# Optimization experiments

Measured on AMD Instinct MI355X. Metric: run time of the kernel, lower is better.

Reference implementation:

```python
import jax, jax.numpy as jnp
from jax import lax

D_MODEL = 2048
BATCH = 2
SEQ = 4096
DEPTH = 1
DEC_BATCH = 32
DEC_SEQ = 1
PAST_LEN = 16384

HEAD_DIM = 64
N_Q_HEADS = 16
N_KV_HEADS = 4
Q_PER_KV = N_Q_HEADS // N_KV_HEADS
D_ATTN = N_Q_HEADS * HEAD_DIM
D_KV = N_KV_HEADS * HEAD_DIM
WINDOW = 128
ATTN_BLOCK = 128
ROPE_THETA = 10000.0
D_RNN = 1024
N_RNN_BLOCKS = 16
RNN_BLOCK = D_RNN // N_RNN_BLOCKS
CONV_WIDTH = 4
LRU_C = 8.0
D_FF = 5632
N_MOD = 9
EPS = 1e-6
D_IN = D_ATTN + 2 * D_KV + 2 * D_RNN + 2 * D_MODEL
SPLITS = (D_ATTN, D_ATTN + D_KV, D_ATTN + 2 * D_KV, D_ATTN + 2 * D_KV + D_RNN,
          D_ATTN + 2 * D_KV + 2 * D_RNN, D_ATTN + 2 * D_KV + 2 * D_RNN + D_MODEL)


def rmsnorm(x, g):
    xf = x.astype(jnp.float32)
    y = xf * lax.rsqrt(jnp.mean(xf * xf, axis=-1, keepdims=True) + EPS)
    return (y * g.astype(jnp.float32)).astype(x.dtype)


def modulate(x, g, shift, scale):
    return rmsnorm(x, g) * (1 + scale) + shift


def swiglu(x, w1, w3, w2):
    return (jax.nn.silu(x @ w1) * (x @ w3)) @ w2


def rope(x, pos):
    half = HEAD_DIM // 2
    inv = ROPE_THETA ** (-jnp.arange(half, dtype=jnp.float32) * 2.0 / HEAD_DIM)
    ang = pos.astype(jnp.float32)[:, None] * inv[None, :]
    cos = jnp.cos(ang)[:, None, :]
    sin = jnp.sin(ang)[:, None, :]
    xf = x.astype(jnp.float32)
    x1, x2 = xf[..., :half], xf[..., half:]
    return jnp.concatenate([x1 * cos - x2 * sin, x2 * cos + x1 * sin], axis=-1).astype(x.dtype)


def sink_softmax(s, sinks):
    sk = sinks.astype(jnp.float32).reshape(N_KV_HEADS, Q_PER_KV, 1, 1)
    m = jnp.maximum(jnp.max(s, axis=-1, keepdims=True), sk)
    p = jnp.exp(s - m)
    return p / (jnp.sum(p, axis=-1, keepdims=True) + jnp.exp(sk - m))


def window_attn_prompt(q, k, v, sinks):
    B, S = q.shape[0], q.shape[1]
    nb = S // ATTN_BLOCK
    qb = q.reshape(B, nb, ATTN_BLOCK, N_KV_HEADS, Q_PER_KV, HEAD_DIM)
    kb = k.reshape(B, nb, ATTN_BLOCK, N_KV_HEADS, HEAD_DIM)
    vb = v.reshape(B, nb, ATTN_BLOCK, N_KV_HEADS, HEAD_DIM)
    pad = ((0, 0), (1, 0), (0, 0), (0, 0), (0, 0))
    kk = jnp.concatenate([jnp.pad(kb[:, :-1], pad), kb], axis=2)
    vv = jnp.concatenate([jnp.pad(vb[:, :-1], pad), vb], axis=2)
    i = jnp.arange(ATTN_BLOCK)[:, None]
    j = jnp.arange(2 * ATTN_BLOCK)[None, :]
    rel = ATTN_BLOCK + i - j
    band = (rel >= 0) & (rel < WINDOW)
    blk = jnp.arange(nb)[:, None, None]
    mask = band[None] & ((blk > 0) | (j[None] >= ATTN_BLOCK))
    s = jnp.einsum('bnqkgd,bnjkd->bnkgqj', qb, kk).astype(jnp.float32) * (HEAD_DIM ** -0.5)
    s = jnp.where(mask[None, :, None, None], s, -jnp.inf)
    p = sink_softmax(s, sinks).astype(v.dtype)
    o = jnp.einsum('bnkgqj,bnjkd->bnqkgd', p, vv)
    return o.reshape(B, S, D_ATTN)


def window_attn_sample(q, k_new, v_new, k_buf, v_buf, sinks):
    DB, T = q.shape[0], q.shape[1]
    kk = jnp.concatenate([k_buf, k_new], axis=1)
    vv = jnp.concatenate([v_buf, v_new], axis=1)
    nbuf = k_buf.shape[1]
    qpos = PAST_LEN + jnp.arange(T)
    kpos = jnp.concatenate([PAST_LEN - nbuf + jnp.arange(nbuf), PAST_LEN + jnp.arange(T)])
    rel = qpos[:, None] - kpos[None, :]
    mask = (rel >= 0) & (rel < WINDOW)
    qg = q.reshape(DB, T, N_KV_HEADS, Q_PER_KV, HEAD_DIM)
    s = jnp.einsum('btkgd,bjkd->bkgtj', qg, kk).astype(jnp.float32) * (HEAD_DIM ** -0.5)
    s = jnp.where(mask[None, None, None], s, -jnp.inf)
    p = sink_softmax(s, sinks).astype(v_new.dtype)
    o = jnp.einsum('bkgtj,bjkd->btkgd', p, vv)
    return o.reshape(DB, T, D_ATTN)


def causal_conv(x, buf, w, b):
    T = x.shape[1]
    xp = jnp.concatenate([buf, x], axis=1)
    y = b
    for t in range(CONV_WIDTH):
        y = y + xp[:, t:t + T] * w[t]
    return y, xp[:, -(CONV_WIDTH - 1):]


def rglru(x, h0, w_rg, b_rg, w_ig, b_ig, lam):
    B, T, _ = x.shape
    xb = x.reshape(B, T, N_RNN_BLOCKS, RNN_BLOCK)
    r = jax.nn.sigmoid(jnp.einsum('bthi,hij->bthj', xb, w_rg).reshape(B, T, D_RNN) + b_rg)
    ig = jax.nn.sigmoid(jnp.einsum('bthi,hij->bthj', xb, w_ig).reshape(B, T, D_RNN) + b_ig)
    log_a = -LRU_C * r.astype(jnp.float32) * jax.nn.softplus(-lam.astype(jnp.float32))
    a = jnp.exp(log_a)
    u = jnp.sqrt(-jnp.expm1(2.0 * log_a)) * (ig * x).astype(jnp.float32)
    u = u.at[:, 0].add(a[:, 0] * h0.astype(jnp.float32))

    def combine(e, l):
        return e[0] * l[0], l[0] * e[1] + l[1]

    _, h = lax.associative_scan(combine, (a, u), axis=1)
    h = h.astype(x.dtype)
    return h, h[:, -1]


def trunk_layer(x, c, pos, conv_buf, h0, k_buf, v_buf, prompt, p):
    mod = jax.nn.silu(c) @ p['w_ada'] + p['b_ada']
    sh1, sc1, ga1, shm, scm, gam, sh2, sc2, ga2 = jnp.split(mod[:, None, :], N_MOD, axis=-1)
    x = x + 0.5 * ga1 * swiglu(modulate(x, p['g_norm_ffn1'], sh1, sc1), p['ffn1_w1'], p['ffn1_w3'], p['ffn1_w2'])
    h = modulate(x, p['g_norm_mix'], shm, scm)
    z = h @ p['w_in']
    q, k, v, rx, rg, g_att, g_rnn = jnp.split(z, SPLITS, axis=-1)
    B, T = x.shape[0], x.shape[1]
    q = rope(rmsnorm(q.reshape(B, T, N_Q_HEADS, HEAD_DIM), p['g_q']), pos)
    k = rope(rmsnorm(k.reshape(B, T, N_KV_HEADS, HEAD_DIM), p['g_k']), pos)
    v = v.reshape(B, T, N_KV_HEADS, HEAD_DIM)
    if prompt:
        o_att = window_attn_prompt(q, k, v, p['sinks'])
        k_state, v_state = k[:, -WINDOW:], v[:, -WINDOW:]
    else:
        o_att = window_attn_sample(q, k, v, k_buf, v_buf, p['sinks'])
        k_state, v_state = k, v
    xc, conv_state = causal_conv(rx, conv_buf, p['conv_w'], p['conv_b'])
    hr, h_last = rglru(xc, h0, p['w_rg'], p['b_rg'], p['w_ig'], p['b_ig'], p['lru_lambda'])
    o_rnn = hr * jax.nn.gelu(rg)
    mix = jax.nn.sigmoid(g_att) * (o_att @ p['w_pa']) + jax.nn.sigmoid(g_rnn) * (o_rnn @ p['w_pr'])
    x = x + gam * (mix @ p['w_out'])
    x = x + 0.5 * ga2 * swiglu(modulate(x, p['g_norm_ffn2'], sh2, sc2), p['ffn2_w1'], p['ffn2_w3'], p['ffn2_w2'])
    return x, k_state, v_state, h_last, conv_state


def setup_inputs(seed: int = 0) -> dict:
    key = jax.random.key(seed)
    ks = jax.random.split(key, 40)
    f32 = jnp.float32

    def nrm(k, shape, scale):
        return jax.random.normal(k, shape, f32) * scale

    a = jax.random.uniform(ks[30], (DEPTH, D_RNN), f32, minval=0.9, maxval=0.999)
    s = a ** 0.125
    lru_lambda = jnp.log(s) - jnp.log1p(-s)
    return {
        'x_prompt': nrm(ks[0], (BATCH, SEQ, D_MODEL), 1.0),
        'x_sample': nrm(ks[1], (DEC_BATCH, DEC_SEQ, D_MODEL), 1.0),
        'c_prompt': nrm(ks[2], (BATCH, D_MODEL), 1.0),
        'c_sample': nrm(ks[3], (DEC_BATCH, D_MODEL), 1.0),
        'cache_k': nrm(ks[4], (DEPTH, DEC_BATCH, WINDOW, N_KV_HEADS, HEAD_DIM), 1.0),
        'cache_v': nrm(ks[5], (DEPTH, DEC_BATCH, WINDOW, N_KV_HEADS, HEAD_DIM), 1.0),
        'state_h': nrm(ks[6], (DEPTH, DEC_BATCH, D_RNN), 0.5),
        'state_conv': nrm(ks[7], (DEPTH, DEC_BATCH, CONV_WIDTH - 1, D_RNN), 1.0),
        'w_ada': nrm(ks[8], (DEPTH, D_MODEL, N_MOD * D_MODEL), D_MODEL ** -0.5),
        'b_ada': nrm(ks[9], (DEPTH, N_MOD * D_MODEL), 0.02),
        'g_norm_ffn1': 1.0 + nrm(ks[10], (DEPTH, D_MODEL), 0.02),
        'g_norm_mix': 1.0 + nrm(ks[11], (DEPTH, D_MODEL), 0.02),
        'g_norm_ffn2': 1.0 + nrm(ks[12], (DEPTH, D_MODEL), 0.02),
        'ffn1_w1': nrm(ks[13], (DEPTH, D_MODEL, D_FF), D_MODEL ** -0.5),
        'ffn1_w3': nrm(ks[14], (DEPTH, D_MODEL, D_FF), D_MODEL ** -0.5),
        'ffn1_w2': nrm(ks[15], (DEPTH, D_FF, D_MODEL), D_FF ** -0.5),
        'ffn2_w1': nrm(ks[16], (DEPTH, D_MODEL, D_FF), D_MODEL ** -0.5),
        'ffn2_w3': nrm(ks[17], (DEPTH, D_MODEL, D_FF), D_MODEL ** -0.5),
        'ffn2_w2': nrm(ks[18], (DEPTH, D_FF, D_MODEL), D_FF ** -0.5),
        'w_in': nrm(ks[19], (DEPTH, D_MODEL, D_IN), D_MODEL ** -0.5),
        'g_q': 1.0 + nrm(ks[20], (DEPTH, HEAD_DIM), 0.02),
        'g_k': 1.0 + nrm(ks[21], (DEPTH, HEAD_DIM), 0.02),
        'sinks': nrm(ks[22], (DEPTH, N_Q_HEADS), 0.5),
        'conv_w': nrm(ks[23], (DEPTH, CONV_WIDTH, D_RNN), CONV_WIDTH ** -0.5),
        'conv_b': nrm(ks[24], (DEPTH, D_RNN), 0.02),
        'w_rg': nrm(ks[25], (DEPTH, N_RNN_BLOCKS, RNN_BLOCK, RNN_BLOCK), RNN_BLOCK ** -0.5),
        'b_rg': nrm(ks[26], (DEPTH, D_RNN), 0.02),
        'w_ig': nrm(ks[27], (DEPTH, N_RNN_BLOCKS, RNN_BLOCK, RNN_BLOCK), RNN_BLOCK ** -0.5),
        'b_ig': nrm(ks[28], (DEPTH, D_RNN), 0.02),
        'lru_lambda': lru_lambda,
        'w_pa': nrm(ks[31], (DEPTH, D_ATTN, D_MODEL), D_ATTN ** -0.5),
        'w_pr': nrm(ks[32], (DEPTH, D_RNN, D_MODEL), D_RNN ** -0.5),
        'w_out': nrm(ks[33], (DEPTH, D_MODEL, D_MODEL), D_MODEL ** -0.5),
    }
# ... rest of the reference not shown
```

## Files before the change

kernel.hip:

```cpp
#include <hip/hip_runtime.h>
#include <hip/hip_cooperative_groups.h>
#include <cstdio>
#include <cstdint>
#include <cmath>
namespace pg8 {
#define PG8_LAS __attribute__((address_space(3)))
typedef unsigned short bf16_t;
typedef short bf16x8 __attribute__((ext_vector_type(8)));
typedef float f32x4 __attribute__((ext_vector_type(4)));
typedef unsigned u32x4 __attribute__((ext_vector_type(4)));
constexpr int BM = 256, BK = 64, HALF = 128, HTB = HALF * BK * 2  , STAGE_BYTES = 8 * HTB, NXCD = 8, WGM = 8;

__host__ __device__ __forceinline__ int lds_byte(int r, int c) { const int st = (r >> 4) * 2 + (c >> 5), rr = r & 15, cc = c & 31, ob = rr * 64 + cc * 2; return st * 1024 + (ob ^ (((ob >> 9) & 1) << 5)); }
__host__ __device__ __forceinline__ void stage_rc(int b, int& R, int& C) { const int st = b / 1024, sb = b % 1024, swz = sb ^ (((sb >> 9) & 1) << 5); R = (st >> 1) * 16 + swz / 64; C = (st & 1) * 32 + (swz % 64) / 2; }
__host__ __device__ __forceinline__ int perm32(int rho) { const int n = rho >> 4, i = rho & 15; return 8 * (i >> 2) + 4 * n + (i & 3); }

struct Unit { int pm, pn; };
struct Gemm { const bf16_t* A; const bf16_t* Bt; int M, N, K; };

struct StaticOrder {
    int nM, nN, nwg, G, c;
    __host__ __device__ void init(int M, int N, int G_, int c_) { nM = M / BM; nN = N / BM; nwg = nM * nN; G = G_; c = c_; }
    __host__ __device__ bool next(int i, Unit& u) const {
        const long L = (long)i * G + c; if (L >= nwg) return false;
// ... 427 lines not shown
#pragma unroll
    for (int i = 0; i < 2; ++i) { const int m = SG_M(i), c = 32 * item + (lane & 31); out[(size_t)m * DM + c] = base[(size_t)m * DM + c] + gs * gate[(size_t)(2 + m) * MODW + c] * o[0][i]; }
}
__device__ __forceinline__ void sg_z(const bf16* XN, const bf16* Win, bf16* ZB, int item, LAS float* red, int wave, int lane) {
    const int nrow[1] = {32 * item}; f32x16 acc[1]; float o[1][2];
    sgemm_acc<1>(XN + (size_t)MPROMPT * DM, DM, Win, DM, nrow, acc, wave, lane); sgemm_reduce<1>(acc, red, o, wave, lane);
#pragma unroll
    for (int i = 0; i < 2; ++i) { const int m = SG_M(i); ZB[(size_t)(MPROMPT + m) * DIN + 32 * item + (lane & 31)] = (bf16)(pk2(o[0][i], 0.f) & 0xffffu); }
}
__device__ __forceinline__ void sg_mix(const bf16* OATT, const bf16* ORNN, const bf16* Wpa, const bf16* Wpr, const bf16* ZB, bf16* MIX, int item, LAS float* red, int wave, int lane) {
    const int nrow[1] = {32 * item}; f32x16 acc[1]; float oa[1][2], orr[1][2];
    sgemm_acc<1>(OATT + (size_t)MPROMPT * DATT, DATT, Wpa, DATT, nrow, acc, wave, lane); sgemm_reduce<1>(acc, red, oa, wave, lane);
    sgemm_acc<1>(ORNN + (size_t)MPROMPT * DRNN, DRNN, Wpr, DRNN, nrow, acc, wave, lane); sgemm_reduce<1>(acc, red, orr, wave, lane);
#pragma unroll
    for (int i = 0; i < 2; ++i) { const int m = SG_M(i), c = 32 * item + (lane & 31); const bf16* zr = ZB + (size_t)(MPROMPT + m) * DIN;
        MIX[(size_t)(MPROMPT + m) * DM + c] = (bf16)(pk2(fsig(bf1(zr[ZGA + c])) * oa[0][i] + fsig(bf1(zr[ZGR + c])) * orr[0][i], 0.f) & 0xffffu); }
}
template <int XORD> __device__ __forceinline__ void norm_rope_row(const bf16* rowp, int hh, const float* g, const float* rp, float scale, float (&o)[4][8]) {
    float v[4][8]; float ss = 0.f;
#pragma unroll
    for (int ks = 0; ks < 4; ++ks) { const v4u w = *(const v4u*)(rowp + 8 * hh + 16 * ks);
        v[ks][0] = bflo(w.x); v[ks][1] = bfhi(w.x); v[ks][2] = bflo(w.y); v[ks][3] = bfhi(w.y); v[ks][4] = bflo(w.z); v[ks][5] = bfhi(w.z); v[ks][6] = bflo(w.w); v[ks][7] = bfhi(w.w);
#pragma unroll
        for (int e = 0; e < 8; ++e) ss += v[ks][e] * v[ks][e]; }
    ss += __shfl_xor(ss, XORD);
    const float rstd = rsqrtf(ss * (1.f / 64.f) + EPSN);
#pragma unroll
    for (int ks = 0; ks < 2; ++ks) { const int d0 = 8 * hh + 16 * ks;
        const f32x4 g0 = *(const f32x4*)(g + d0), g1 = *(const f32x4*)(g + d0 + 4), h0 = *(const f32x4*)(g + d0 + 32), h1 = *(const f32x4*)(g + d0 + 36);
        const f32x4 c0 = *(const f32x4*)(rp + d0), c1 = *(const f32x4*)(rp + d0 + 4), s0 = *(const f32x4*)(rp + 32 + d0), s1 = *(const f32x4*)(rp + 36 + d0);
#pragma unroll
        for (int e = 0; e < 8; ++e) { const float ga = e < 4 ? g0[e & 3] : g1[e & 3], gb = e < 4 ? h0[e & 3] : h1[e & 3], cc = e < 4 ? c0[e & 3] : c1[e & 3], sn = e < 4 ? s0[e & 3] : s1[e & 3];
            const float x1 = v[ks][e] * rstd * ga, x2 = v[ks + 2][e] * rstd * gb;
            o[ks][e] = (x1 * cc - x2 * sn) * scale; o[ks + 2][e] = (x2 * cc + x1 * sn) * scale; } }
}
constexpr int KS_STRIDE = 144, VT_STRIDE = 520, KS_BYTES = 256 * KS_STRIDE, VT_BYTES = 64 * VT_STRIDE;
__device__ __forceinline__ void attn_item(const Args& A, LAS unsigned char* lds, int b, int blk, int kvh, int tid, int wave, int lane) {
    unsigned char* ws = A.ws; const bf16* Z = (const bf16*)(ws + WS_HZ); const float* rope = (const float*)(ws + WS_ROPE); bf16* OATT = (bf16*)(ws + WS_OATT);
    LAS unsigned char* Ks = lds; LAS unsigned char* Vt = lds + KS_BYTES;
    {
        const int key = tid >> 1, hh = tid & 1, t = blk * 128 - 128 + key;
        if (t >= 0) {
            const bf16* zr = Z + (size_t)(b * SEQ + t) * DIN;
            float o[4][8]; norm_rope_row<1>(zr + ZK + kvh * 64, hh, A.in[21], rope + (size_t)t * 64, 1.f, o);
#pragma unroll
            for (int ks = 0; ks < 4; ++ks) *(LAS bf16x8*)(Ks + key * KS_STRIDE + (8 * hh + 16 * ks) * 2) = pack8(o[ks]);
            v4u vv[4];
#pragma unroll
            for (int i = 0; i < 4; ++i) vv[i] = *(const v4u*)(zr + ZV + kvh * 64 + 32 * hh + 8 * i);
#pragma unroll
            for (int i = 0; i < 4; ++i) { const unsigned wv[4] = {vv[i].x, vv[i].y, vv[i].z, vv[i].w};
#pragma unroll
                for (int e = 0; e < 4; ++e) { const int d = 32 * hh + 8 * i + 2 * e;
                    *(LAS bf16*)(Vt + d * VT_STRIDE + key * 2) = (bf16)(wv[e] & 0xffffu); *(LAS bf16*)(Vt + (d + 1) * VT_STRIDE + key * 2) = (bf16)(wv[e] >> 16); } }
            if (blk == SEQ / 128 - 1 && key >= 128) {
                float* kp = A.out + O_KP + ((size_t)(b * 128 + key - 128) * 4 + kvh) * 64; float* vp = A.out + O_VP + ((size_t)(b * 128 + key - 128) * 4 + kvh) * 64;
#pragma unroll
                for (int ks = 0; ks < 4; ++ks) { *(f32x4*)(kp + 8 * hh + 16 * ks) = (f32x4){o[ks][0], o[ks][1], o[ks][2], o[ks][3]}; *(f32x4*)(kp + 8 * hh + 16 * ks + 4) = (f32x4){o[ks][4], o[ks][5], o[ks][6], o[ks][7]}; }
#pragma unroll
                for (int i = 0; i < 4; ++i) { *(f32x4*)(vp + 32 * hh + 8 * i) = (f32x4){bflo(vv[i].x), bfhi(vv[i].x), bflo(vv[i].y), bfhi(vv[i].y)}; *(f32x4*)(vp + 32 * hh + 8 * i + 4) = (f32x4){bflo(vv[i].z), bfhi(vv[i].z), bflo(vv[i].w), bfhi(vv[i].w)}; }
            }
        } else {
#pragma unroll
            for (int ks = 0; ks < 4; ++ks) *(LAS v4u*)(Ks + key * KS_STRIDE + (8 * hh + 16 * ks) * 2) = (v4u){0u, 0u, 0u, 0u};
#pragma unroll
            for (int d = 0; d < 32; ++d) *(LAS bf16*)(Vt + (32 * hh + d) * VT_STRIDE + key * 2) = (bf16)0;
        }
    }
    __syncthreads();
    const int g = wave >> 1, head = kvh * 4 + g, hh = lane >> 5, l31 = lane & 31;
    const float sink = A.in[22][head];
#pragma unroll 1
    for (int qt = 0; qt < 2; ++qt) {
        const int i0 = (wave & 1) * 64 + 32 * qt, qi = i0 + l31, t = blk * 128 + qi; const size_t row = (size_t)b * SEQ + t;
        bf16x8 qf[4];
        { float o[4][8]; norm_rope_row<32>(Z + row * DIN + ZQ + head * 64, hh, A.in[20], rope + (size_t)t * 64, 0.125f, o);
#pragma unroll
          for (int ks = 0; ks < 4; ++ks) qf[ks] = pack8(o[ks]); }
        const int kt0 = i0 >> 5;
        f32x16 s[5];
#pragma unroll
        for (int kk = 0; kk < 5; ++kk) {
#pragma unroll
            for (int r = 0; r < 16; ++r) s[kk][r] = 0.f;
#pragma unroll
            for (int ks = 0; ks < 4; ++ks) { const bf16x8 kf = *(const LAS bf16x8*)(Ks + (32 * (kt0 + kk) + l31) * KS_STRIDE + (8 * hh + 16 * ks) * 2); s[kk] = MFMA32(kf, qf[ks], s[kk]); } }
        float mx = sink;
#pragma unroll
        for (int kk = 0; kk < 5; ++kk)
#pragma unroll
            for (int r = 0; r < 16; ++r) { const int j = 32 * (kt0 + kk) + 8 * (r >> 2) + 4 * hh + (r & 3); const bool ok = (j > qi) && (j <= qi + 128) && (blk > 0 || j >= 128);
                s[kk][r] = ok ? s[kk][r] : -INFINITY; mx = fmaxf(mx, s[kk][r]); }
        mx = fmaxf(mx, __shfl_xor(mx, 32));
        float l = 0.f;
#pragma unroll
        for (int kk = 0; kk < 5; ++kk)
#pragma unroll
            for (int r = 0; r < 16; ++r) { const float p = fexp(s[kk][r] - mx); s[kk][r] = p; l += p; }
        l += __shfl_xor(l, 32);
        const float inv = 1.f / (l + fexp(sink - mx));
        f32x16 oacc[2];
#pragma unroll
        for (int dt = 0; dt < 2; ++dt)
#pragma unroll
            for (int r = 0; r < 16; ++r) oacc[dt][r] = 0.f;
#pragma unroll
        for (int kk = 0; kk < 5; ++kk)
#pragma unroll
            for (int s2 = 0; s2 < 2; ++s2) { float pv[8];
#pragma unroll
                for (int e = 0; e < 8; ++e) pv[e] = s[kk][8 * s2 + e];
                const bf16x8 pf = pack8(pv);
#pragma unroll
                for (int dt = 0; dt < 2; ++dt) { const LAS unsigned char* vp = Vt + (32 * dt + l31) * VT_STRIDE + (32 * (kt0 + kk) + 16 * s2 + 4 * hh) * 2;
                    const v2u lo = *(const LAS v2u*)vp, hi = *(const LAS v2u*)(vp + 16); const v4u a4 = (v4u){lo.x, lo.y, hi.x, hi.y};
                    oacc[dt] = MFMA32(__builtin_bit_cast(bf16x8, a4), pf, oacc[dt]); } }
        bf16* op = OATT + row * DATT + head * 64;
#pragma unroll
        for (int dt = 0; dt < 2; ++dt)
#pragma unroll
            for (int g4 = 0; g4 < 4; ++g4) *(v2u*)(op + 32 * dt + 8 * g4 + 4 * hh) = (v2u){pk2(oacc[dt][4 * g4] * inv, oacc[dt][4 * g4 + 1] * inv), pk2(oacc[dt][4 * g4 + 2] * inv, oacc[dt][4 * g4 + 3] * inv)};
    }
    __syncthreads();
}
__device__ __forceinline__ void attn_sample_item(const Args& A, LAS float* wl  , int bs, int head, int lane) {
    unsigned char* ws = A.ws; const bf16* Z = (const bf16*)(ws + WS_HZ); const float* rp = (const float*)(ws + WS_ROPE) + (size_t)4096 * 64; bf16* OATT = (bf16*)(ws + WS_OATT);
    const int kvh = head >> 2, d = lane, f = d & 31; const size_t row = MPROMPT + bs;
    const bf16* zr = Z + row * DIN;
    const float cs = rp[f], sn = rp[32 + f];
    float q = bf1(zr[ZQ + head * 64 + d]); { const float rstd = rsqrtf(wave_sum(q * q) * (1.f / 64.f) + EPSN); q = q * rstd * A.in[20][d]; const float qo = __shfl_xor(q, 32); q = (d < 32 ? q * cs - qo * sn : q * cs + qo * sn) * 0.125f; }
    float kn = bf1(zr[ZK + kvh * 64 + d]); { const float rstd = rsqrtf(wave_sum(kn * kn) * (1.f / 64.f) + EPSN); kn = kn * rstd * A.in[21][d]; const float ko = __shfl_xor(kn, 32); kn = d < 32 ? kn * cs - ko * sn : kn * cs + ko * sn; }
    const float vn = bf1(zr[ZV + kvh * 64 + d]);
    if ((head & 3) == 0) { A.out[O_KS + ((size_t)bs * 4 + kvh) * 64 + d] = kn; A.out[O_VS + ((size_t)bs * 4 + kvh) * 64 + d] = vn; }
    const float snew = wave_sum(q * kn);
    wl[d] = q; LDS_WAIT();
    const float* ck = A.in[4] + (size_t)bs * 128 * 256 + kvh * 64; const float* cv = A.in[5] + (size_t)bs * 128 * 256 + kvh * 64;
    float s0 = 0.f, s1 = 0.f;
    { const float* k0 = ck + (size_t)lane * 256; const float* k1 = ck + (size_t)(lane + 64) * 256;
#pragma unroll
      for (int i = 0; i < 16; ++i) { const f32x4 qv = *(const LAS f32x4*)(wl + 4 * i), a = *(const f32x4*)(k0 + 4 * i), c = *(const f32x4*)(k1 + 4 * i);
          s0 += (qv.x * a.x + qv.y * a.y) + (qv.z * a.z + qv.w * a.w); s1 += (qv.x * c.x + qv.y * c.y) + (qv.z * c.z + qv.w * c.w); } }
    if (lane == 0) s0 = snew;
    const float sink = A.in[22][head];
    const float mx = fmaxf(wave_max(fmaxf(s0, s1)), sink);
    const float p0 = fexp(s0 - mx), p1 = fexp(s1 - mx);
    const float inv = 1.f / (wave_sum(p0 + p1) + fexp(sink - mx));
    wl[64 + lane] = p0; wl[128 + lane] = p1; LDS_WAIT();
    float o = wl[64] * vn;
#pragma unroll 8
    for (int j = 1; j < 128; ++j) o += wl[64 + j] * cv[(size_t)j * 256 + d];
    OATT[row * DATT + head * 64 + d] = (bf16)(pk2(o * inv, 0.f) & 0xffffu);
    LDS_WAIT();
}
template <bool FINAL> __device__ __forceinline__ void rnn_item(const Args& A, LAS float* xcs  , int b, int c, int wave, int lane) {
    unsigned char* ws = A.ws; const bf16* Z = (const bf16*)(ws + WS_HZ); bf16* ORNN = (bf16*)(ws + WS_ORNN); float* CA = (float*)(ws + WS_CA); float* CH = (float*)(ws + WS_CH);
    const int hh = lane >> 5, l31 = lane & 31, t00 = c * TCHUNK;
#pragma unroll 1
    for (int hb2 = 0; hb2 < 2; ++hb2) {
        const int hb = 2 * wave + hb2, ch = hb * 64 + lane;
        {
            const float cw0 = A.in[23][ch], cw1 = A.in[23][DRNN + ch], cw2 = A.in[23][2 * DRNN + ch], cw3 = A.in[23][3 * DRNN + ch], cb = A.in[24][ch];
            const bf16* zc = Z + (size_t)b * SEQ * DIN + ZRX + ch;
            float x3 = t00 >= 3 ? bf1(zc[(size_t)(t00 - 3) * DIN]) : 0.f, x2 = t00 >= 2 ? bf1(zc[(size_t)(t00 - 2) * DIN]) : 0.f, x1 = t00 >= 1 ? bf1(zc[(size_t)(t00 - 1) * DIN]) : 0.f;
#pragma unroll 8
            for (int k = 0; k < TCHUNK; ++k) { const float x0 = bf1(zc[(size_t)(t00 + k) * DIN]); xcs[k * 65 + lane] = cb + cw3 * x0 + cw2 * x1 + cw1 * x2 + cw0 * x3; x3 = x2; x2 = x1; x1 = x0; }
            if (FINAL && c == NCHUNK - 1) { A.out[O_CP + ((size_t)b * 3 + 0) * DRNN + ch] = x3; A.out[O_CP + ((size_t)b * 3 + 1) * DRNN + ch] = x2; A.out[O_CP + ((size_t)b * 3 + 2) * DRNN + ch] = x1; }
        }
        LDS_WAIT();
#pragma unroll 1
        for (int nt = 0; nt < 2; ++nt) {
            const int j = hb * 64 + 32 * nt + l31;
            bf16x8 wf[2][4];
#pragma unroll
            for (int gt = 0; gt < 2; ++gt) { const float* wg = A.in[gt == 0 ? 25 : 27] + (size_t)hb * 4096 + 32 * nt + l31;
#pragma unroll
                for (int ks = 0; ks < 4; ++ks) { float v[8];
#pragma unroll
                    for (int e = 0; e < 8; ++e) v[e] = wg[(8 * hh + 16 * ks + e) * 64];
                    wf[gt][ks] = pack8(v); } }
            const float brg = A.in[26][j], big = A.in[28][j], sp = log1pf(expf(-A.in[29][j]));
            float H = 0.f, Ap = 1.f;
            if (FINAL) { for (int cc = 0; cc < c; ++cc) { const size_t o = ((size_t)b * NCHUNK + cc) * DRNN + j; H = CA[o] * H + CH[o]; } }
#pragma unroll 1
            for (int tt = 0; tt < 2; ++tt) {
                const int t0 = t00 + 32 * tt;
                f32x16 ar, ai;
#pragma unroll
                for (int r = 0; r < 16; ++r) { ar[r] = 0.f; ai[r] = 0.f; }
#pragma unroll
                for (int ks = 0; ks < 4; ++ks) { float v[8];
#pragma unroll
                    for (int e = 0; e < 8; ++e) v[e] = xcs[(32 * tt + l31) * 65 + 8 * hh + 16 * ks + e];
                    const bf16x8 af = pack8(v); ar = MFMA32(af, wf[0][ks], ar); ai = MFMA32(af, wf[1][ks], ai); }
                float rgv[16];
                if (FINAL) {
#pragma unroll
                    for (int r = 0; r < 16; ++r) { const int tk = 8 * (r >> 2) + 4 * hh + (r & 3); rgv[r] = bf1(Z[((size_t)b * SEQ + t0 + tk) * DIN + ZRG + j]); } }
#pragma unroll
                for (int r = 0; r < 16; ++r) { const int tk = 8 * (r >> 2) + 4 * hh + (r & 3);
                    const float rg_ = fsig(ar[r] + brg), ig_ = fsig(ai[r] + big); const float la = -8.f * rg_ * sp; const float a = fexp(la);
                    const float mult = sqrtf(fmaxf(-expm1f(2.f * la), 0.f)); ar[r] = a; ai[r] = mult * ig_ * xcs[(32 * tt + tk) * 65 + 32 * nt + l31]; }
                float Hs[4];
#pragma unroll
                for (int g4 = 0; g4 < 4; ++g4) { float Aa = 1.f, U = 0.f;
#pragma unroll
                    for (int r4 = 0; r4 < 4; ++r4) { const float a = ar[4 * g4 + r4]; U = a * U + ai[4 * g4 + r4]; Aa *= a; }
                    const float pA = __shfl_xor(Aa, 32), pU = __shfl_xor(U, 32);
                    const float A0 = hh == 0 ? Aa : pA, U0 = hh == 0 ? U : pU, A1 = hh == 0 ? pA : Aa, U1 = hh == 0 ? pU : U;
                    const float Hs0 = H; H = A0 * H + U0; const float Hs1 = H; H = A1 * H + U1; Hs[g4] = hh == 0 ? Hs0 : Hs1; Ap *= A0 * A1; }
                if (FINAL) {
#pragma unroll
                    for (int g4 = 0; g4 < 4; ++g4) { float h = Hs[g4];
#pragma unroll
                        for (int r4 = 0; r4 < 4; ++r4) { const int r = 4 * g4 + r4, tk = 8 * g4 + 4 * hh + r4; h = ar[r] * h + ai[r];
                            ORNN[((size_t)b * SEQ + t0 + tk) * DRNN + j] = (bf16)(pk2(h * gelu_tanh(rgv[r]), 0.f) & 0xffffu); } } }
            }
            if (!FINAL) { if (hh == 0) { const size_t o = ((size_t)b * NCHUNK + c) * DRNN + j; CA[o] = Ap; CH[o] = H; } }
            else if (c == NCHUNK - 1 && hh == 0) A.out[O_HP + (size_t)b * DRNN + j] = H;
        }
        LDS_WAIT();
    }
}
__device__ __forceinline__ void rnn_sample_item(const Args& A, int bs, int hb, int lane) {
    unsigned char* ws = A.ws; const bf16* Z = (const bf16*)(ws + WS_HZ); bf16* ORNN = (bf16*)(ws + WS_ORNN);
    const int ch = hb * 64 + lane; const size_t row = MPROMPT + bs;
    const float* sc = A.in[7] + (size_t)bs * 3 * DRNN + ch; const float b0 = sc[0], b1 = sc[DRNN], b2 = sc[2 * DRNN];
    const float rx = bf1(Z[row * DIN + ZRX + ch]), rg = bf1(Z[row * DIN + ZRG + ch]);
    const float xc = A.in[24][ch] + A.in[23][ch] * b0 + A.in[23][DRNN + ch] * b1 + A.in[23][2 * DRNN + ch] * b2 + A.in[23][3 * DRNN + ch] * rx;
    const float* wr = A.in[25] + (size_t)hb * 4096 + lane; const float* wi = A.in[27] + (size_t)hb * 4096 + lane;
    float ar = A.in[26][ch], ai = A.in[28][ch];
#pragma unroll 16
    for (int i = 0; i < 64; ++i) { const float xi = __shfl(xc, i); ar += xi * wr[i * 64]; ai += xi * wi[i * 64]; }
    const float rg_ = fsig(ar), ig_ = fsig(ai), la = -8.f * rg_ * log1pf(expf(-A.in[29][ch])), a = expf(la), mult = sqrtf(fmaxf(-expm1f(2.f * la), 0.f));
    const float h = a * A.in[6][(size_t)bs * DRNN + ch] + mult * ig_ * xc;
    A.out[O_HS + (size_t)bs * DRNN + ch] = h;
    ORNN[row * DRNN + ch] = (bf16)(pk2(h * gelu_tanh(rg), 0.f) & 0xffffu);
    float* co = A.out + O_CS + (size_t)bs * 3 * DRNN + ch; co[0] = b1; co[DRNN] = b2; co[2 * DRNN] = rx;
}

#define XB_TMO      128
#define XB_XCNT(j)  (256  + 64 * (j))
#define XB_XSUB(j)  (1280 + 64 * (j))
#define XB_XGEN(j)  (2304 + 64 * (j))
#define XB_TOP      3328
#define XB_TOPGEN   3392
#define XCD_BAR_WORDS 3456
#define XB_SPIN_CAP (1u << 18)

__device__ __forceinline__ unsigned xb_ld(unsigned* p)              { return __hip_atomic_load(p, __ATOMIC_RELAXED, __HIP_MEMORY_SCOPE_AGENT); }
__device__ __forceinline__ unsigned xb_add(unsigned* p, unsigned v) { return __hip_atomic_fetch_add(p, v, __ATOMIC_RELAXED, __HIP_MEMORY_SCOPE_AGENT); }
__device__ __forceinline__ unsigned xb_xcc_id() { return (unsigned)__builtin_amdgcn_s_getreg((3 << 11) | 20) & 0xFu; }
#define XB_SPIN(cond, bar) do { unsigned _sp = 0; while (cond) { __builtin_amdgcn_s_sleep(1); \
    if ((++_sp & 255u) == 0u) { if (xb_ld(&(bar)[XB_TMO])) break; if (_sp > XB_SPIN_CAP) { atomicAdd(&(bar)[XB_TMO], 1u); break; } } } } while (0)

struct XcdBarrier {
    unsigned* bar; unsigned x;
    volatile LAS unsigned* st;
};

__device__ __forceinline__ XcdBarrier xcd_barrier_post(unsigned* bar, volatile LAS unsigned* st) {
    XcdBarrier b; b.bar = bar; b.x = xb_xcc_id(); b.st = st;
    if (threadIdx.x == 0) (void)xb_add(&bar[XB_XCNT(b.x)], 1u);
    return b;
}
__device__ __forceinline__ void xcd_barrier_complete(unsigned* bar, unsigned x, unsigned& nloc, unsigned& nx) {
    const unsigned G = gridDim.x * gridDim.y * gridDim.z;
    unsigned sum, cnt, mine, sp = 0u;
    for (;;) {
        sum = 0u; cnt = 0u; mine = 0u;
#pragma unroll
        for (unsigned j = 0; j < 16; ++j) { const unsigned c = xb_ld(&bar[XB_XCNT(j)]); sum += c; cnt += (c > 0u) ? 1u : 0u; mine = (j == x) ? c : mine; }
        if (sum == G) break;
        __builtin_amdgcn_s_sleep(1);
        if ((++sp & 255u) == 0u) { if (xb_ld(&bar[XB_TMO])) break; if (sp > XB_SPIN_CAP) { atomicAdd(&bar[XB_TMO], 1u); break; } }
    }
    nloc = mine > 0u ? mine : 1u; nx = cnt > 0u ? cnt : 1u;
}

__device__ __forceinline__ void xcd_barrier(const XcdBarrier& b) {
    asm volatile("s_waitcnt vmcnt(0)" ::: "memory");
    __syncthreads();
    if (threadIdx.x == 0) {
        unsigned* bar = b.bar;
        __builtin_amdgcn_s_waitcnt(0);
        unsigned nloc = b.st[0], nx = b.st[1];
        if (nloc == 0u) { xcd_barrier_complete(bar, b.x, nloc, nx); b.st[0] = nloc; b.st[1] = nx; }
        const unsigned old = xb_add(&bar[XB_XSUB(b.x)], 1u);
        const unsigned gen = old / nloc;
        if (old + 1u == (gen + 1u) * nloc) {
            __builtin_amdgcn_fence(__ATOMIC_RELEASE, "agent");
            asm volatile("s_waitcnt vmcnt(0)" ::: "memory");
            const unsigned og = xb_add(&bar[XB_TOP], 1u);
            const unsigned tg = og / nx;
            if (og + 1u == (tg + 1u) * nx) xb_add(&bar[XB_TOPGEN], 1u);
            else XB_SPIN(xb_ld(&bar[XB_TOPGEN]) == tg, bar);
            __builtin_amdgcn_fence(__ATOMIC_ACQUIRE, "agent");
            xb_add(&bar[XB_XGEN(b.x)], 1u);
            asm volatile("s_waitcnt vmcnt(0)" ::: "memory");
        } else {
            XB_SPIN(xb_ld(&bar[XB_XGEN(b.x)]) == gen, bar);
            __builtin_amdgcn_fence(__ATOMIC_ACQUIRE, "agent");
            asm volatile("s_waitcnt vmcnt(0)" ::: "memory");
        }
    }
    __syncthreads();
}

__global__ void __launch_bounds__(NTHREADS, 2) mk_fwd(Args args) {
    extern __shared__ __attribute__((aligned(16))) unsigned char lds_raw[];
    LAS unsigned char* lds = (LAS unsigned char*)lds_raw;
    const int tid = threadIdx.x, lane = tid & 63, wave = __builtin_amdgcn_readfirstlane(tid >> 6);
    const int G = gridDim.x, bx = blockIdx.x;
    unsigned char* ws = args.ws;
    const int lo = args.ph_lo, hi = args.ph_hi;
    if (tid < 16) ((LAS unsigned*)(lds + MISC_OFF))[tid] = 0u;
    __syncthreads();
    if (hi > 1000) cg::this_grid().sync();
    XcdBarrier bar; bar.bar = (unsigned*)(ws + WS_BAR); bar.x = 0; bar.st = nullptr;
    if (hi - lo > 1) bar = xcd_barrier_post((unsigned*)(ws + WS_BAR), (volatile LAS unsigned*)(lds + MISC_OFF));
    bf16* XN = (bf16*)(ws + WS_XN); bf16* HB = (bf16*)(ws + WS_HZ); bf16* ZB = (bf16*)(ws + WS_HZ); float* XB = (float*)(ws + WS_X); float* MOD = (float*)(ws + WS_MOD);
    bf16* OATT = (bf16*)(ws + WS_OATT); bf16* ORNN = (bf16*)(ws + WS_ORNN); bf16* MIX = (bf16*)(ws + WS_MIX);
#ifndef PH_MASK
#define PH_MASK 0x1fff
#endif
#define IN(k) (((PH_MASK >> (k)) & 1) && lo <= (k) && (k) < hi)
#define SEAM(k) do { if (IN(k) && IN((k) + 1)) { xcd_barrier(bar); } } while (0)

    if (IN(0)) { p0_prologue(args, lds, tid, wave, lane); } SEAM(0);
    if (IN(1)) { norm_phase(args.in[0], args.in[1], args.in[10], MOD, 0, XN, wave, lane); } SEAM(1);
    LAS float* red = (LAS float*)lds;
    const float* MODS = MOD;
    if (IN(2)) { for (int it = bx - 128; it >= 0 && it < DFF / 32; it += 128) sg_ffn_up(XN, (const bf16*)(ws + WS_W13A), HB, it, red, wave, lane);
        pg8::Gemm g{XN, (const bf16*)(ws + WS_W13A), MPROMPT, 2 * DFF, DM}; pg8::StaticOrder S; S.init(MPROMPT, 2 * DFF, G, bx); pg8::EpiSwiGLU E{HB, DFF};
        pg8::gemm_phase<pg8::EpiSwiGLU, pg8::StaticOrder, true, true>(lds, g, S, E); } SEAM(2);
    if (IN(3)) { for (int it = bx; it < DM / 32; it += G) sg_res(HB + (size_t)MPROMPT * DFF, DFF, (const bf16*)(ws + WS_W2A), args.in[1], XB + (size_t)MPROMPT * DM, MODS + 2 * DM, 0.5f, it, red, wave, lane);
        pg8::Gemm g{HB, (const bf16*)(ws + WS_W2A), MPROMPT, DM, DFF}; pg8::StaticOrder S; S.init(MPROMPT, DM, G, bx); pg8::EpiRes E{args.in[0], args.in[1], XB, MOD + 2 * DM, 0.5f};
        pg8::gemm_phase<pg8::EpiRes, pg8::StaticOrder, true, true>(lds, g, S, E); } SEAM(3);
    if (IN(4)) { norm_phase(XB, XB + (size_t)MPROMPT * DM, args.in[11], MOD, 3, XN, wave, lane); } SEAM(4);
    if (IN(5)) { for (int it = bx - 192; it >= 0 && it < DIN / 32; it += 64) sg_z(XN, (const bf16*)(ws + WS_WIN), ZB, it, red, wave, lane);
        pg8::Gemm g{XN, (const bf16*)(ws + WS_WIN), MPROMPT, DIN, DM}; pg8::StaticOrder S; S.init(MPROMPT, DIN, G, bx); pg8::EpiBf16<0> E{ZB, DIN, nullptr, 0, 0, 1.f};
        pg8::gemm_phase<pg8::EpiBf16<0>, pg8::StaticOrder, true, true>(lds, g, S, E); } SEAM(5);
    if (IN(6)) {
#ifndef NO_ATTN
        for (int it = bx; it < 256; it += G) attn_item(args, lds, it >> 7, (it >> 2) & 31, it & 3, tid, wave, lane);
#endif
#ifndef NO_RNN
        for (int it = bx; it < 2 * NCHUNK; it += G) rnn_item<false>(args, (LAS float*)(lds + wave * 16640), it / NCHUNK, it % NCHUNK, wave, lane);
#endif
        __syncthreads();
#ifndef NO_SATTN
        for (int it = (G - 1 - bx) * NWAVES + wave; it < NSAMP * 16; it += G * NWAVES) attn_sample_item(args, (LAS float*)(lds + wave * 768), it >> 4, it & 15, lane);
#endif
    } SEAM(6);
    if (IN(7)) {
        for (int it = bx; it < 2 * NCHUNK; it += G) rnn_item<true>(args, (LAS float*)(lds + wave * 16640), it / NCHUNK, it % NCHUNK, wave, lane);
        for (int it = (G - 1 - bx) * NWAVES + wave; it < NSAMP * 16; it += G * NWAVES) rnn_sample_item(args, it >> 4, it & 15, lane);
        __syncthreads();
        pg8::Gemm g{OATT, (const bf16*)(ws + WS_WPA), MPROMPT, DM, DATT}; pg8::StaticOrder S; S.init(MPROMPT, DM, G, bx); pg8::EpiGateMix<false> E{MIX, ZB + ZGA};
        pg8::gemm_phase<pg8::EpiGateMix<false>, pg8::StaticOrder, true, true>(lds, g, S, E); } SEAM(7);
    if (IN(8)) { for (int it = bx; it < DM / 32; it += G) sg_mix(OATT, ORNN, (const bf16*)(ws + WS_WPA), (const bf16*)(ws + WS_WPR), ZB, MIX, it, red, wave, lane);
        pg8::Gemm g{ORNN, (const bf16*)(ws + WS_WPR), MPROMPT, DM, DRNN}; pg8::StaticOrder S; S.init(MPROMPT, DM, G, bx); pg8::EpiGateMix<true> E{MIX, ZB + ZGR};
        pg8::gemm_phase<pg8::EpiGateMix<true>, pg8::StaticOrder, true, true>(lds, g, S, E); } SEAM(8);
    if (IN(9)) { for (int it = bx; it < DM / 32; it += G) sg_res(MIX + (size_t)MPROMPT * DM, DM, (const bf16*)(ws + WS_WOUT), XB + (size_t)MPROMPT * DM, XB + (size_t)MPROMPT * DM, MODS + 5 * DM, 1.f, it, red, wave, lane);
        pg8::Gemm g{MIX, (const bf16*)(ws + WS_WOUT), MPROMPT, DM, DM}; pg8::StaticOrder S; S.init(MPROMPT, DM, G, bx); pg8::EpiRes E{XB, XB + (size_t)MPROMPT * DM, XB, MOD + 5 * DM, 1.f};
        pg8::gemm_phase<pg8::EpiRes, pg8::StaticOrder, true, true>(lds, g, S, E); } SEAM(9);
    if (IN(10)) { norm_phase(XB, XB + (size_t)MPROMPT * DM, args.in[12], MOD, 6, XN, wave, lane); } SEAM(10);
    if (IN(11)) { for (int it = bx - 128; it >= 0 && it < DFF / 32; it += 128) sg_ffn_up(XN, (const bf16*)(ws + WS_W13B), HB, it, red, wave, lane);
        pg8::Gemm g{XN, (const bf16*)(ws + WS_W13B), MPROMPT, 2 * DFF, DM}; pg8::StaticOrder S; S.init(MPROMPT, 2 * DFF, G, bx); pg8::EpiSwiGLU E{HB, DFF};
        pg8::gemm_phase<pg8::EpiSwiGLU, pg8::StaticOrder, true, true>(lds, g, S, E); } SEAM(11);
    if (IN(12)) { for (int it = bx; it < DM / 32; it += G) sg_res(HB + (size_t)MPROMPT * DFF, DFF, (const bf16*)(ws + WS_W2B), XB + (size_t)MPROMPT * DM, args.out + O_Y + (size_t)MPROMPT * DM, MODS + 8 * DM, 0.5f, it, red, wave, lane);
        pg8::Gemm g{HB, (const bf16*)(ws + WS_W2B), MPROMPT, DM, DFF}; pg8::StaticOrder S; S.init(MPROMPT, DM, G, bx); pg8::EpiRes E{XB, XB + (size_t)MPROMPT * DM, args.out + O_Y, MOD + 8 * DM, 0.5f};
        pg8::gemm_phase<pg8::EpiRes, pg8::StaticOrder, true, true>(lds, g, S, E); }
#undef IN
#undef SEAM
}

extern "C" void kernel_launch(void* const* d_in, const int* in_sizes, int n_in, void* d_out, int out_size, void* d_ws, size_t ws_size, hipStream_t stream) {
    static int grid = 0;
    if (grid == 0) {
        if (n_in != 33 || out_size != (int)O_END || ws_size < WS_END) { fprintf(stderr, "kernel_launch: unexpected shapes: n_in %d out %d ws %zu\n", n_in, out_size, ws_size); grid = -1; return; }
        int dev = 0, cus = 0, per_cu = 0;
        hipGetDevice(&dev); hipDeviceGetAttribute(&cus, hipDeviceAttributeMultiprocessorCount, dev);
        hipFuncSetAttribute((const void*)mk_fwd, hipFuncAttributeMaxDynamicSharedMemorySize, LDS_BYTES);
        hipOccupancyMaxActiveBlocksPerMultiprocessor(&per_cu, (const void*)mk_fwd, NTHREADS, LDS_BYTES);
        if (per_cu < 1) { fprintf(stderr, "kernel_launch: occupancy query says %d blocks per CU\n", per_cu); grid = -1; return; }
        grid = cus;
    }
    if (grid < 0) return;
    Args a{};
    for (int i = 0; i < 33; ++i) a.in[i] = (const float*)d_in[i];
    a.out = (float*)d_out; a.ws = (unsigned char*)d_ws;
#if MK_ONE_LAUNCH
    if (hipMemsetAsync((char*)d_ws + WS_BAR, 0, 65536, stream) != hipSuccess) { fprintf(stderr, "memset failed\n"); return; }
    a.ph_lo = 0; a.ph_hi = 13;
    void* kargs[] = {&a};
    hipError_t e = hipLaunchCooperativeKernel((const void*)mk_fwd, dim3(grid), dim3(NTHREADS), kargs, LDS_BYTES, stream);
    if (e != hipSuccess) fprintf(stderr, "cooperative launch failed: %s (grid %d)\n", hipGetErrorString(e), grid);
#else
    for (int p = 0; p < 13; ++p) { a.ph_lo = p; a.ph_hi = p + 1; hipLaunchKernelGGL(mk_fwd, dim3(grid), dim3(NTHREADS), LDS_BYTES, stream, a); }
#endif
}
```

Before: 1.900 ms.

## Split RG-LRU items per head block and vectorize conv loads

Each rnn work item now covers a single 64-channel block per wave instead of looping over two. This doubles the number of items so more workgroups take part in the chunked scan phases. The causal conv now loads 8 bf16 channels per lane with vector loads across time rows instead of one scalar strided load per channel. The prefix-state fold over earlier chunks batches its loads 8 at a time to expose memory parallelism. The cost is redundant loads of the conv history rows and weights.

```diff
diff --git a/kernel.hip b/kernel.hip
--- a/kernel.hip
+++ b/kernel.hip
@@ -603,74 +603,89 @@
     OATT[row * DATT + head * 64 + d] = (bf16)(pk2(o * inv, 0.f) & 0xffffu);
     LDS_WAIT();
 }
-template <bool FINAL> __device__ __forceinline__ void rnn_item(const Args& A, LAS float* xcs  , int b, int c, int wave, int lane) {
+template <bool FINAL> __device__ __forceinline__ void rnn_item(const Args& A, LAS float* xcs  , int b, int c, int hb, int lane) {
     unsigned char* ws = A.ws; const bf16* Z = (const bf16*)(ws + WS_HZ); bf16* ORNN = (bf16*)(ws + WS_ORNN); float* CA = (float*)(ws + WS_CA); float* CH = (float*)(ws + WS_CH);
-    const int hh = lane >> 5, l31 = lane & 31, t00 = c * TCHUNK;
+    const int hh = lane >> 5, l31 = lane & 31, t00 = c * TCHUNK, ch0 = hb * 64;
+    const float* cw = A.in[23] + ch0; const float* cbp = A.in[24] + ch0;
 #pragma unroll 1
-    for (int hb2 = 0; hb2 < 2; ++hb2) {
-        const int hb = 2 * wave + hb2, ch = hb * 64 + lane;
-        {
-            const float cw0 = A.in[23][ch], cw1 = A.in[23][DRNN + ch], cw2 = A.in[23][2 * DRNN + ch], cw3 = A.in[23][3 * DRNN + ch], cb = A.in[24][ch];
-            const bf16* zc = Z + (size_t)b * SEQ * DIN + ZRX + ch;
-            float x3 = t00 >= 3 ? bf1(zc[(size_t)(t00 - 3) * DIN]) : 0.f, x2 = t00 >= 2 ? bf1(zc[(size_t)(t00 - 2) * DIN]) : 0.f, x1 = t00 >= 1 ? bf1(zc[(size_t)(t00 - 1) * DIN]) : 0.f;
-#pragma unroll 8
-            for (int k = 0; k < TCHUNK; ++k) { const float x0 = bf1(zc[(size_t)(t00 + k) * DIN]); xcs[k * 65 + lane] = cb + cw3 * x0 + cw2 * x1 + cw1 * x2 + cw0 * x3; x3 = x2; x2 = x1; x1 = x0; }
-            if (FINAL && c == NCHUNK - 1) { A.out[O_CP + ((size_t)b * 3 + 0) * DRNN + ch] = x3; A.out[O_CP + ((size_t)b * 3 + 1) * DRNN + ch] = x2; A.out[O_CP + ((size_t)b * 3 + 2) * DRNN + ch] = x1; }
+    for (int tt = 0; tt < 2; ++tt) {
+        const int t = t00 + 32 * tt + l31; const bf16* zr = Z + ((size_t)b * SEQ + t) * DIN + ZRX + ch0 + 8 * hh;
+#pragma unroll 2
+        for (int ks = 0; ks < 4; ++ks) {
+            const v4u z0 = {0u, 0u, 0u, 0u};
+            const v4u x0 = *(const v4u*)(zr + 16 * ks), x1 = t >= 1 ? *(const v4u*)(zr + 16 * ks - DIN) : z0, x2 = t >= 2 ? *(const v4u*)(zr + 16 * ks - 2 * DIN) : z0, x3 = t >= 3 ? *(const v4u*)(zr + 16 * ks - 3 * DIN) : z0;
+            const int cg = 8 * hh + 16 * ks; float xc[8];
+#pragma unroll
+            for (int q = 0; q < 2; ++q) { const f32x4 w0 = *(const f32x4*)(cw + cg + 4 * q), w1 = *(const f32x4*)(cw + DRNN + cg + 4 * q), w2 = *(const f32x4*)(cw + 2 * DRNN + cg + 4 * q), w3 = *(const f32x4*)(cw + 3 * DRNN + cg + 4 * q), bb = *(const f32x4*)(cbp + cg + 4 * q);
+                const unsigned a0 = q == 0 ? x0.x : x0.z, a1 = q == 0 ? x0.y : x0.w, b0 = q == 0 ? x1.x : x1.z, b1 = q == 0 ? x1.y : x1.w, c0 = q == 0 ? x2.x : x2.z, c1 = q == 0 ? x2.y : x2.w, d0 = q == 0 ? x3.x : x3.z, d1 = q == 0 ? x3.y : x3.w;
+                xc[4 * q + 0] = bb.x + w3.x * bflo(a0) + w2.x * bflo(b0) + w1.x * bflo(c0) + w0.x * bflo(d0);
+                xc[4 * q + 1] = bb.y + w3.y * bfhi(a0) + w2.y * bfhi(b0) + w1.y * bfhi(c0) + w0.y * bfhi(d0);
+                xc[4 * q + 2] = bb.z + w3.z * bflo(a1) + w2.z * bflo(b1) + w1.z * bflo(c1) + w0.z * bflo(d1);
+                xc[4 * q + 3] = bb.w + w3.w * bfhi(a1) + w2.w * bfhi(b1) + w1.w * bfhi(c1) + w0.w * bfhi(d1); }
+#pragma unroll
+            for (int e = 0; e < 8; ++e) xcs[(32 * tt + l31) * 65 + cg + e] = xc[e];
+            if (FINAL && c == NCHUNK - 1 && tt == 1 && l31 >= 29) { float* cp = A.out + O_CP + ((size_t)b * 3 + (l31 - 29)) * DRNN + ch0 + cg;
+                *(f32x4*)cp = (f32x4){bflo(x0.x), bfhi(x0.x), bflo(x0.y), bfhi(x0.y)}; *(f32x4*)(cp + 4) = (f32x4){bflo(x0.z), bfhi(x0.z), bflo(x0.w), bfhi(x0.w)}; }
         }
-        LDS_WAIT();
+    }
+    LDS_WAIT();
 #pragma unroll 1
-        for (int nt = 0; nt < 2; ++nt) {
-            const int j = hb * 64 + 32 * nt + l31;
-            bf16x8 wf[2][4];
-#pragma unroll
-            for (int gt = 0; gt < 2; ++gt) { const float* wg = A.in[gt == 0 ? 25 : 27] + (size_t)hb * 4096 + 32 * nt + l31;
-#pragma unroll
-                for (int ks = 0; ks < 4; ++ks) { float v[8];
-#pragma unroll
-                    for (int e = 0; e < 8; ++e) v[e] = wg[(8 * hh + 16 * ks + e) * 64];
-                    wf[gt][ks] = pack8(v); } }
-            const float brg = A.in[26][j], big = A.in[28][j], sp = log1pf(expf(-A.in[29][j]));
-            float H = 0.f, Ap = 1.f;
-            if (FINAL) { for (int cc = 0; cc < c; ++cc) { const size_t o = ((size_t)b * NCHUNK + cc) * DRNN + j; H = CA[o] * H + CH[o]; } }
+    for (int nt = 0; nt < 2; ++nt) {
+        const int j = ch0 + 32 * nt + l31;
+        bf16x8 wf[2][4];
+#pragma unroll
+        for (int gt = 0; gt < 2; ++gt) { const float* wg = A.in[gt == 0 ? 25 : 27] + (size_t)hb * 4096 + 32 * nt + l31;
+#pragma unroll
+            for (int ks = 0; ks < 4; ++ks) { float v[8];
+#pragma unroll
+                for (int e = 0; e < 8; ++e) v[e] = wg[(8 * hh + 16 * ks + e) * 64];
+                wf[gt][ks] = pack8(v); } }
+        const float brg = A.in[26][j], big = A.in[28][j], sp = log1pf(expf(-A.in[29][j]));
+        float H = 0.f, Ap = 1.f;
+        if (FINAL) { const float* pa = CA + (size_t)b * NCHUNK * DRNN + j; const float* ph = CH + (size_t)b * NCHUNK * DRNN + j;
+            for (int c0 = 0; c0 < c; c0 += 8) { float ca[8], cv[8];
+#pragma unroll
+                for (int u = 0; u < 8; ++u) { ca[u] = pa[(size_t)(c0 + u) * DRNN]; cv[u] = ph[(size_t)(c0 + u) * DRNN]; }
+#pragma unroll
+                for (int u = 0; u < 8; ++u) H = (c0 + u < c) ? ca[u] * H + cv[u] : H; } }
 #pragma unroll 1
-            for (int tt = 0; tt < 2; ++tt) {
-                const int t0 = t00 + 32 * tt;
-                f32x16 ar, ai;
-#pragma unroll
-                for (int r = 0; r < 16; ++r) { ar[r] = 0.f; ai[r] = 0.f; }
-#pragma unroll
-                for (int ks = 0; ks < 4; ++ks) { float v[8];
-#pragma unroll
-                    for (int e = 0; e < 8; ++e) v[e] = xcs[(32 * tt + l31) * 65 + 8 * hh + 16 * ks + e];
-                    const bf16x8 af = pack8(v); ar = MFMA32(af, wf[0][ks], ar); ai = MFMA32(af, wf[1][ks], ai); }
-                float rgv[16];
-                if (FINAL) {
-#pragma unroll
-                    for (int r = 0; r < 16; ++r) { const int tk = 8 * (r >> 2) + 4 * hh + (r & 3); rgv[r] = bf1(Z[((size_t)b * SEQ + t0 + tk) * DIN + ZRG + j]); } }
-#pragma unroll
-                for (int r = 0; r < 16; ++r) { const int tk = 8 * (r >> 2) + 4 * hh + (r & 3);
-                    const float rg_ = fsig(ar[r] + brg), ig_ = fsig(ai[r] + big); const float la = -8.f * rg_ * sp; const float a = fexp(la);
-                    const float mult = sqrtf(fmaxf(-expm1f(2.f * la), 0.f)); ar[r] = a; ai[r] = mult * ig_ * xcs[(32 * tt + tk) * 65 + 32 * nt + l31]; }
-                float Hs[4];
-#pragma unroll
-                for (int g4 = 0; g4 < 4; ++g4) { float Aa = 1.f, U = 0.f;
-#pragma unroll
-                    for (int r4 = 0; r4 < 4; ++r4) { const float a = ar[4 * g4 + r4]; U = a * U + ai[4 * g4 + r4]; Aa *= a; }
-                    const float pA = __shfl_xor(Aa, 32), pU = __shfl_xor(U, 32);
-                    const float A0 = hh == 0 ? Aa : pA, U0 = hh == 0 ? U : pU, A1 = hh == 0 ? pA : Aa, U1 = hh == 0 ? pU : U;
-                    const float Hs0 = H; H = A0 * H + U0; const float Hs1 = H; H = A1 * H + U1; Hs[g4] = hh == 0 ? Hs0 : Hs1; Ap *= A0 * A1; }
-                if (FINAL) {
-#pragma unroll
-                    for (int g4 = 0; g4 < 4; ++g4) { float h = Hs[g4];
-#pragma unroll
-                        for (int r4 = 0; r4 < 4; ++r4) { const int r = 4 * g4 + r4, tk = 8 * g4 + 4 * hh + r4; h = ar[r] * h + ai[r];
-                            ORNN[((size_t)b * SEQ + t0 + tk) * DRNN + j] = (bf16)(pk2(h * gelu_tanh(rgv[r]), 0.f) & 0xffffu); } } }
-            }
-            if (!FINAL) { if (hh == 0) { const size_t o = ((size_t)b * NCHUNK + c) * DRNN + j; CA[o] = Ap; CH[o] = H; } }
-            else if (c == NCHUNK - 1 && hh == 0) A.out[O_HP + (size_t)b * DRNN + j] = H;
+        for (int tt = 0; tt < 2; ++tt) {
+            const int t0 = t00 + 32 * tt;
+            f32x16 ar, ai;
+#pragma unroll
+            for (int r = 0; r < 16; ++r) { ar[r] = 0.f; ai[r] = 0.f; }
+#pragma unroll
+            for (int ks = 0; ks < 4; ++ks) { float v[8];
+#pragma unroll
+                for (int e = 0; e < 8; ++e) v[e] = xcs[(32 * tt + l31) * 65 + 8 * hh + 16 * ks + e];
+                const bf16x8 af = pack8(v); ar = MFMA32(af, wf[0][ks], ar); ai = MFMA32(af, wf[1][ks], ai); }
+            float rgv[16];
+            if (FINAL) {
+#pragma unroll
+                for (int r = 0; r < 16; ++r) { const int tk = 8 * (r >> 2) + 4 * hh + (r & 3); rgv[r] = bf1(Z[((size_t)b * SEQ + t0 + tk) * DIN + ZRG + j]); } }
+#pragma unroll
+            for (int r = 0; r < 16; ++r) { const int tk = 8 * (r >> 2) + 4 * hh + (r & 3);
+                const float rg_ = fsig(ar[r] + brg), ig_ = fsig(ai[r] + big); const float la = -8.f * rg_ * sp; const float a = fexp(la);
+                const float mult = sqrtf(fmaxf(-expm1f(2.f * la), 0.f)); ar[r] = a; ai[r] = mult * ig_ * xcs[(32 * tt + tk) * 65 + 32 * nt + l31]; }
+            float Hs[4];
+#pragma unroll
+            for (int g4 = 0; g4 < 4; ++g4) { float Aa = 1.f, U = 0.f;
+#pragma unroll
+                for (int r4 = 0; r4 < 4; ++r4) { const float a = ar[4 * g4 + r4]; U = a * U + ai[4 * g4 + r4]; Aa *= a; }
+                const float pA = __shfl_xor(Aa, 32), pU = __shfl_xor(U, 32);
+                const float A0 = hh == 0 ? Aa : pA, U0 = hh == 0 ? U : pU, A1 = hh == 0 ? pA : Aa, U1 = hh == 0 ? pU : U;
+                const float Hs0 = H; H = A0 * H + U0; const float Hs1 = H; H = A1 * H + U1; Hs[g4] = hh == 0 ? Hs0 : Hs1; Ap *= A0 * A1; }
+            if (FINAL) {
+#pragma unroll
+                for (int g4 = 0; g4 < 4; ++g4) { float h = Hs[g4];
+#pragma unroll
+                    for (int r4 = 0; r4 < 4; ++r4) { const int r = 4 * g4 + r4, tk = 8 * g4 + 4 * hh + r4; h = ar[r] * h + ai[r];
+                        ORNN[((size_t)b * SEQ + t0 + tk) * DRNN + j] = (bf16)(pk2(h * gelu_tanh(rgv[r]), 0.f) & 0xffffu); } } }
         }
-        LDS_WAIT();
-    }
+        if (!FINAL) { if (hh == 0) { const size_t o = ((size_t)b * NCHUNK + c) * DRNN + j; CA[o] = Ap; CH[o] = H; } }
+        else if (c == NCHUNK - 1 && hh == 0) A.out[O_HP + (size_t)b * DRNN + j] = H;
+    }
+    LDS_WAIT();
 }
 __device__ __forceinline__ void rnn_sample_item(const Args& A, int bs, int hb, int lane) {
     unsigned char* ws = A.ws; const bf16* Z = (const bf16*)(ws + WS_HZ); bf16* ORNN = (bf16*)(ws + WS_ORNN);
@@ -796,7 +811,7 @@
         for (int it = bx; it < 256; it += G) attn_item(args, lds, it >> 7, (it >> 2) & 31, it & 3, tid, wave, lane);
 #endif
 #ifndef NO_RNN
-        for (int it = bx; it < 2 * NCHUNK; it += G) rnn_item<false>(args, (LAS float*)(lds + wave * 16640), it / NCHUNK, it % NCHUNK, wave, lane);
+        for (int it = bx; it < 4 * NCHUNK; it += G) rnn_item<false>(args, (LAS float*)(lds + wave * 16640), it >> 7, (it >> 1) & 63, (it & 1) * 8 + wave, lane);
 #endif
         __syncthreads();
 #ifndef NO_SATTN
@@ -804,7 +819,7 @@
 #endif
     } SEAM(6);
     if (IN(7)) {
-        for (int it = bx; it < 2 * NCHUNK; it += G) rnn_item<true>(args, (LAS float*)(lds + wave * 16640), it / NCHUNK, it % NCHUNK, wave, lane);
+        for (int it = bx; it < 4 * NCHUNK; it += G) rnn_item<true>(args, (LAS float*)(lds + wave * 16640), it >> 7, (it >> 1) & 63, (it & 1) * 8 + wave, lane);
         for (int it = (G - 1 - bx) * NWAVES + wave; it < NSAMP * 16; it += G * NWAVES) rnn_sample_item(args, it >> 4, it & 15, lane);
         __syncthreads();
         pg8::Gemm g{OATT, (const bf16*)(ws + WS_WPA), MPROMPT, DM, DATT}; pg8::StaticOrder S; S.init(MPROMPT, DM, G, bx); pg8::EpiGateMix<false> E{MIX, ZB + ZGA};
```

After: 1.812 ms. 4.6% less time.
